# Optimization experiments

Measured on AMD Instinct MI355X. Metric: run time of the kernel, lower is better.

Reference implementation:

```python
import math
import jax
import jax.numpy as jnp
from jax import lax

D_MODEL = 1024
BATCH = 4
SEQ = 8192
DEPTH = 2

CTX_LEN = 256
GRID_W = 64
D_MIX = D_MODEL
D_FF = 4 * D_MODEL
N_MOD = 6
EPS = 1e-6

HY_WIDTH = D_MIX // 4
HY_ORDER = 2
HY_SHORT = 3
HY_EMB = 33
HY_BANDS = (HY_EMB - 1) // 2
HY_FFN = 64
HY_TARGET = 1e-2
HY_FAST_PCT = 0.3
HY_SLOW_PCT = 1.5
HY_COLS = (HY_ORDER + 1) * HY_WIDTH
HY_FILT_OUT = 2 * HY_ORDER * HY_WIDTH

RET_DK = 64
RET_DV = 64
RET_HEADS = (D_MIX // 4) // RET_DV
RET_CHUNK = 128
RET_COLS = RET_HEADS * (2 * RET_DK + 2 * RET_DV)

MLA_V = 64
MLA_HEADS = (D_MIX // 2) // MLA_V
MLA_NOPE = 64
MLA_ROPE = 32
MLA_QK = MLA_NOPE + MLA_ROPE
MLA_Q_LORA = D_MODEL // 4
MLA_KV_LORA = D_MODEL // 8
MLA_COLS = MLA_Q_LORA + MLA_KV_LORA + MLA_ROPE
ROPE_BASE = 10000.0
ATTN_BLOCK = 128

IN_COLS = HY_COLS + RET_COLS + MLA_COLS


def rms_norm(x, gain):
    xf = x.astype(jnp.float32)
    y = xf * lax.rsqrt(jnp.mean(xf * xf, axis=-1, keepdims=True) + EPS)
    return (y * gain.astype(jnp.float32)).astype(x.dtype)


def modulate(x, gain, shift, scale):
    return rms_norm(x, gain) * (1 + scale) + shift


def ada_terms(cond, w, b):
    m = jax.nn.silu(cond) @ w + b
    return jnp.split(m[..., None, :], N_MOD, axis=-1)


def squared_relu_mlp(h, w1, w2):
    return jnp.square(jax.nn.relu(h @ w1)) @ w2


def short_conv(u, w, b):
    L = u.shape[1]
    pad = HY_SHORT // 2
    up = jnp.pad(u, ((0, 0), (pad, pad), (0, 0)))
    out = b
    for j in range(HY_SHORT):
        out = out + up[:, j:j + L] * w[j]
    return out


def hyena_filter_spectrum(L, w1, b1, sin_freq, w2, b2, w3):
    f32 = jnp.float32
    t = jnp.linspace(0.0, 1.0, L, dtype=f32)[:, None]
    bands = jnp.linspace(1e-4, HY_BANDS - 1, HY_BANDS, dtype=f32)[None, :]
    ang = (2.0 * math.pi / L) * jnp.arange(L, dtype=f32)[:, None] * bands
    z = jnp.concatenate([t, jnp.cos(ang), -jnp.sin(ang)], axis=-1)
    h = jnp.sin(sin_freq[0] * (z @ w1 + b1))
    h = jnp.sin(sin_freq[1] * (h @ w2 + b2))
    h = (h @ w3).reshape(L, 2, HY_ORDER, HY_WIDTH)
    max_decay = math.log(HY_TARGET) / HY_FAST_PCT
    min_decay = math.log(HY_TARGET) / HY_SLOW_PCT
    deltas = jnp.abs(jnp.linspace(min_decay, max_decay, HY_WIDTH, dtype=f32))
    h = h * jnp.exp(-t[:, :, None, None] * deltas)
    fwd, bwd = h[:, 0], h[:, 1]
    kern = jnp.concatenate([(fwd[0] + bwd[0])[None], fwd[1:], jnp.zeros_like(fwd[:1]), bwd[1:][::-1]], axis=0)
    kern = kern / jnp.sum(jnp.abs(kern), axis=0, keepdims=True)
    return jnp.fft.rfft(kern, axis=0)


def long_conv(z, kf, bias):
    L = z.shape[1]
    zf = z.astype(jnp.float32)
    y = jnp.fft.irfft(jnp.fft.rfft(zf, n=2 * L, axis=1) * kf, n=2 * L, axis=1)[:, :L]
    return (y + zf * bias).astype(z.dtype)


def hyena_mixer(u, conv_w, conv_b, w1, b1, sin_freq, w2, b2, w3, bias):
    f32 = jnp.float32
    L = u.shape[1]
    u = short_conv(u, conv_w, conv_b)
    x1, x2, v = jnp.split(u, 3, axis=-1)
    kf = hyena_filter_spectrum(L, w1.astype(f32), b1.astype(f32), sin_freq.astype(f32),
                               w2.astype(f32), b2.astype(f32), w3.astype(f32))
    bias = bias.astype(f32)
    z = x1 * long_conv(v, kf[:, 0], bias[0])
    return x2 * long_conv(z, kf[:, 1], bias[1])


def retention_heads(cols):
    B, L, _ = cols.shape
    hk, hv = RET_HEADS * RET_DK, RET_HEADS * RET_DV
    q, k, v, g = jnp.split(cols, [hk, 2 * hk, 2 * hk + hv], axis=-1)
    to_heads = lambda a, d: a.reshape(B, L, RET_HEADS, d).transpose(0, 2, 1, 3)
    return to_heads(q, RET_DK), to_heads(k, RET_DK) * RET_DK ** -0.5, to_heads(v, RET_DV), g


def retention_final_state(k, v, log_gamma):
    L = k.shape[2]
    w = jnp.exp(log_gamma[:, None] * (L - 1 - jnp.arange(L, dtype=jnp.float32)))
    return jnp.einsum('bhld,bhle,hl->bhde', k.astype(jnp.float32), v.astype(jnp.float32), w)


def retention_chunkwise(q, k, v, log_gamma, s0):
    f32 = jnp.float32
    B, H, L, dk = q.shape
    dv = v.shape[-1]
    C = RET_CHUNK
    N = L // C
    qc = q.astype(f32).reshape(B, H, N, C, dk)
    kc = k.astype(f32).reshape(B, H, N, C, dk)
    vc = v.astype(f32).reshape(B, H, N, C, dv)
    pos = jnp.arange(C, dtype=f32)
    lg = log_gamma[:, None]
    diff = pos[:, None] - pos[None, :]
    decay = jnp.where(diff >= 0, jnp.exp(lg[:, :, None] * jnp.maximum(diff, 0.0)), 0.0)
    scores = jnp.einsum('bhncd,bhnmd->bhncm', qc, kc) * decay[:, None]
    inner = jnp.einsum('bhncm,bhnme->bhnce', scores, vc)
    zeta = jnp.exp(lg * (C - 1 - pos))
    xi = jnp.exp(lg * (pos + 1))
    chunk_kv = jnp.einsum('bhnmd,bhnme,hm->nbhde', kc, vc, zeta)
    g_chunk = jnp.exp(log_gamma * C)[:, None, None]

    def step(s, kv):
        return g_chunk * s + kv, s

    _, s_prev = lax.scan(step, s0.astype(f32), chunk_kv)
    cross = jnp.einsum('bhncd,nbhde,hc->bhnce', qc, s_prev, xi)
    return (inner + cross).reshape(B, H, L, dv)


def retention_bidir(q, k, v, lg_f, lg_b, s_f, s_b):
    flip = lambda a: jnp.flip(a, axis=2)
    out_f = retention_chunkwise(q, k, v, lg_f, s_f)
    out_b = flip(retention_chunkwise(flip(q), flip(k), flip(v), lg_b, s_b))
    return out_f + out_b


def retention_output(o, g):
    B, H, L, dv = o.shape
    o = o * lax.rsqrt(jnp.mean(o * o, axis=-1, keepdims=True) + EPS)
    o = o.transpose(0, 2, 1, 3).reshape(B, L, H * dv).astype(g.dtype)
    return jax.nn.silu(g) * o


def axial_rope_tables(L, dtype):
    f32 = jnp.float32
    rows = L // GRID_W
    row = jnp.repeat(jnp.arange(rows), GRID_W).astype(f32)
    col = jnp.tile(jnp.arange(GRID_W), rows).astype(f32)
    n_freq = MLA_ROPE // 4
    inv = ROPE_BASE ** (-jnp.arange(n_freq, dtype=f32) / n_freq)
    ang_r = row[:, None] * inv
    ang_c = col[:, None] * inv
    return tuple(a[:, None, :].astype(dtype) for a in
                 (jnp.cos(ang_r), jnp.sin(ang_r), jnp.cos(ang_c), jnp.sin(ang_c)))


def rotate(x, cos, sin):
    x1, x2 = jnp.split(x, 2, axis=-1)
    return jnp.concatenate([x1 * cos - x2 * sin, x1 * sin + x2 * cos], axis=-1)


def apply_axial_rope(x, cos_r, sin_r, cos_c, sin_c):
    xr, xc = jnp.split(x, 2, axis=-1)
    return jnp.concatenate([rotate(xr, cos_r, sin_r), rotate(xc, cos_c, sin_c)], axis=-1)


def mla_split(cols):
    return jnp.split(cols, [MLA_Q_LORA, MLA_Q_LORA + MLA_KV_LORA], axis=-1)


def mla_queries(c_q, q_norm_g, w_uq, rope):
    B, L, _ = c_q.shape
    q = (rms_norm(c_q, q_norm_g) @ w_uq).reshape(B, L, MLA_HEADS, MLA_QK)
    q_nope, q_rope = q[..., :MLA_NOPE], q[..., MLA_NOPE:]
    if rope is not None:
        q_rope = apply_axial_rope(q_rope, *rope)
    return jnp.concatenate([q_nope, q_rope], axis=-1) * MLA_QK ** -0.5


def mla_keys_values(c_kv, k_rope, kv_norm_g, w_ukv, rope):
    B, L, _ = c_kv.shape
    kv = (rms_norm(c_kv, kv_norm_g) @ w_ukv).reshape(B, L, MLA_HEADS, MLA_NOPE + MLA_V)
    k_nope, v = kv[..., :MLA_NOPE], kv[..., MLA_NOPE:]
    k_rope = k_rope[:, :, None, :]
    if rope is not None:
        k_rope = apply_axial_rope(k_rope, *rope)
    k = jnp.concatenate([k_nope, jnp.broadcast_to(k_rope, (B, L, MLA_HEADS, MLA_ROPE))], axis=-1)
    return k, v


def block_softmax_attention(q, k, v):
    B, Lq, H, dq = q.shape
    nb = Lq // ATTN_BLOCK
    qb = jnp.moveaxis(q.reshape(B, nb, ATTN_BLOCK, H, dq), 1, 0)

    def one_block(qi):
        s = jnp.einsum('bqhd,bkhd->bhqk', qi, k, preferred_element_type=jnp.float32)
        p = jax.nn.softmax(s, axis=-1).astype(v.dtype)
        return jnp.einsum('bhqk,bkhd->bqhd', p, v)

    o = lax.map(one_block, qb)
    return jnp.moveaxis(o, 0, 1).reshape(B, Lq, H * v.shape[-1])


def trunk_layer(x, xc, c, c_ctx, rope, p, last):
    f32 = jnp.float32
    sh1, sc1, ga1, sh2, sc2, ga2 = ada_terms(c, p['w_ada'], p['b_ada'])
    csh1, csc1, cga1, csh2, csc2, cga2 = ada_terms(c_ctx, p['w_ada'], p['b_ada'])

    u = modulate(x, p['norm1_g'], sh1, sc1) @ p['w_in']
    uc = modulate(xc, p['norm1_g'], csh1, csc1) @ p['w_in']
    u_hy, u_ret, u_mla = jnp.split(u, [HY_COLS, HY_COLS + RET_COLS], axis=-1)
    uc_hy, uc_ret, uc_mla = jnp.split(uc, [HY_COLS, HY_COLS + RET_COLS], axis=-1)
    hy_params = (p['hy_conv_w'], p['hy_conv_b'], p['hy_ffn_w1'], p['hy_ffn_b1'], p['hy_sin_freq'],
                 p['hy_ffn_w2'], p['hy_ffn_b2'], p['hy_ffn_w3'], p['hy_bias'])

    hy = hyena_mixer(u_hy, *hy_params)

    lg = jnp.log1p(-jnp.exp(p['ret_log_decay'].astype(f32)))
    q, k, v, g = retention_heads(u_ret)
    cq, ck, cv, cg = retention_heads(uc_ret)
    s_f = retention_final_state(ck, cv, lg[0])
    s_b = retention_final_state(jnp.flip(ck, axis=2), jnp.flip(cv, axis=2), lg[1])
    ret = retention_output(retention_bidir(q, k, v, lg[0], lg[1], s_f, s_b), g)

    lcq, lckv, lkr = mla_split(u_mla)
    ccq, cckv, ckr = mla_split(uc_mla)
    k_ctx, v_ctx = mla_keys_values(cckv, ckr, p['mla_kv_norm_g'], p['mla_w_ukv'], None)
    k_lat, v_lat = mla_keys_values(lckv, lkr, p['mla_kv_norm_g'], p['mla_w_ukv'], rope)
    q_lat = mla_queries(lcq, p['mla_q_norm_g'], p['mla_w_uq'], rope)
    att = block_softmax_attention(q_lat, jnp.concatenate([k_lat, k_ctx], axis=1),
                                  jnp.concatenate([v_lat, v_ctx], axis=1))

    x = x + ga1 * (jnp.concatenate([hy, ret, att], axis=-1) @ p['w_out'])
    x = x + ga2 * squared_relu_mlp(modulate(x, p['norm2_g'], sh2, sc2), p['mlp_w1'], p['mlp_w2'])

    if not last:
        hy_c = hyena_mixer(uc_hy, *hy_params)
        zero = jnp.zeros_like(s_f)
# ... rest of the reference not shown
```

## Files before the change

### kernel.hip

```cpp
#include <hip/hip_runtime.h>
#include <hip/hip_cooperative_groups.h>
namespace cg = cooperative_groups;

#ifndef MULTI_LAUNCH
#define MULTI_LAUNCH 0
#endif

#define DI __device__ __forceinline__
#define NI __device__ __noinline__
typedef unsigned short u16;
typedef short bf16x8 __attribute__((ext_vector_type(8)));
typedef float f32x16 __attribute__((ext_vector_type(16)));
typedef __bf16 bf2_t __attribute__((ext_vector_type(2)));
typedef unsigned u32x4 __attribute__((ext_vector_type(4)));
#define MFMA32(a, b, c) __builtin_amdgcn_mfma_f32_32x32x16_bf16((a), (b), (c), 0, 0, 0)

constexpr int NB = 4, SEQ = 8192, LCTX = 256, DM = 1024, DFF = 4096;
constexpr int TLAT = NB * SEQ;
constexpr int TALL = TLAT + NB * LCTX;
constexpr int NIN = 2208, NINP = 2304;
constexpr int LKEY = SEQ + LCTX;
constexpr int NCH = 66;
constexpr int SMEM_BYTES = 73728;
#ifndef SUBSEL
// ... 708 lines not shown
  part = wave_sum(part);
  __syncthreads();
  if ((n & 63) == 0) red[n >> 6] = part;
  __syncthreads();
  float inv = 1.f / (red[0] + red[1] + red[2] + red[3]);
  if (n == 0) { KC[256] = (f + bsum) * inv; KC[0] = 0.f; }
  else { KC[256 + n] = f * inv; KC[256 - n] = bsum * inv; }
  __syncthreads();
}

DI void phase_p3(const Params& p, int l, char* smem) {
  const int lane = tidx() & 63, r = lane & 31, h = lane >> 5;
  const int n_uq = (l == 0 ? 132 : 128) * 6, n_ukv = 132 * 8, n_r1 = 16 * NCH, n_ff = 512, n_fc = (l == 0 ? 512 : 0);
  const int total = n_uq + n_ukv + n_r1 + n_ff + n_fc;
  const char* wl = p.ws + OFF_W + (size_t)l * WL_SIZE;
  u16* Q = (u16*)(p.ws + OFF_Q);
  u16* KF = (u16*)(p.ws + OFF_KF);
  u16* VT = (u16*)(p.ws + OFF_VT);
  for (int it = blockIdx.x; it < total; it += gridDim.x) {
    int q = it;
    if (q < n_uq) {
      int mt = q / 6, nt = q - mt * 6;
      if (SUB_ON(0)) gemm_tile<true, false, false, 1>((const u16*)(p.ws + OFF_CQ), 256, (const u16*)(wl + WL_WUQ), 256, 256, mt * 256, nt * 128, nullptr, 0, smem,
        [&](int row, int col, float v, const float* rs) __attribute__((always_inline)) {
          const float qscale = 0.10206207261596577f * 1.4426950408889634f;
          v *= rs[row - mt * 256];
          if ((col % 96) >= 64) {
            int b, t, key, cond;
            row_info(row, b, t, key, cond);
            float vr = rope_apply((const float2*)(p.ws + OFF_ROPE), v, col & 31, t);
            if (row < TLAT) v = vr;
          }
          return v * qscale;
        },
        [&](int row, int col) __attribute__((always_inline)) -> u16* { return Q + (size_t)row * 768 + col; });
    } else if ((q -= n_uq) < n_ukv) {
      int mt = q >> 3, nt = q & 7;
      if (nt < 4) {
        if (SUB_ON(1)) gemm_tile<true, false, false, 1>((const u16*)(p.ws + OFF_CKV), 128, (const u16*)(wl + WL_WUKV), 128, 128, mt * 256, nt * 128, nullptr, 0, smem,
          [&](int row, int col, float v, const float* rs) __attribute__((always_inline)) { return v * rs[row - mt * 256]; },
          [&](int row, int col) __attribute__((always_inline)) -> u16* {
            int b, t, key, cond;
            row_info(row, b, t, key, cond);
            return KF + ((size_t)(b * 8 + (col >> 6)) * LKEY + key) * 96 + (col & 63);
          });
      } else {
        if (SUB_ON(1)) gemm_tile<true, true, true, 2>((const u16*)(p.ws + OFF_CKV), 128, (const u16*)(wl + WL_WUKV), 128, 128, mt * 256, nt * 128, nullptr, 0, smem,
          [&](int row, int col, float v, const float* rs) __attribute__((always_inline)) { return v * rs[row - mt * 256]; },
          [&](int row, int col) __attribute__((always_inline)) -> u16* {
            int b, t, key, cond;
            row_info(row, b, t, key, cond);
            return VT + ((size_t)(b * 8 + ((col - 512) >> 6)) * 64 + ((col - 512) & 63)) * LKEY + key;
          });
      }
    } else if ((q -= n_ukv) < n_r1) {
      int bh = q / NCH, ci = q - bh * NCH;
      if (SUB_ON(2)) ret_kv_item(p, l, bh >> 2, bh & 3, ci, smem);
    } else if ((q -= n_r1) < n_ff) {
      if (SUB_ON(3)) filt_fft_item(p, l, q >> 8, q & 255, smem);
    } else {
      q -= n_ff;
      if (SUB_ON(4)) filt_ctx_item(p, l, q >> 8, q & 255, smem);
    }
  }
}

DI void phase_scan(const Params& p, int l) {
  float* ST = (float*)(p.ws + OFF_ST);
  for (int idx = blockIdx.x * 256 + tidx(); idx < 2 * 16 * 4096; idx += gridDim.x * 256) {
    int dir = idx >> 16, bh = (idx >> 12) & 15, el = idx & 4095, hh = bh & 3;
    float* base = ST + (size_t)((dir * 16 + bh) * NCH) * 4096 + el;
    float lg = log1pf(-expf(p.in[I_RLD][l * 8 + dir * 4 + hh]));
    float gC = expf(lg * 128.f);
    float s = 0.f;
    if (dir == 0) {
      for (int ci = 0; ci < NCH; ci++) { float tmp = base[(size_t)ci * 4096]; base[(size_t)ci * 4096] = s; s = gC * s + tmp; }
    } else {
      for (int ci = 1; ci >= 0; ci--) { float tmp = base[(size_t)ci * 4096]; base[(size_t)ci * 4096] = s; s = gC * s + tmp; }
      for (int ci = NCH - 1; ci >= 2; ci--) { float tmp = base[(size_t)ci * 4096]; base[(size_t)ci * 4096] = s; s = gC * s + tmp; }
    }
  }
}

DI void attn_item(const Params& p, int b, int hh, int qrow0, int key0, int nkeys, char* smem) {
  u16* Ks = (u16*)smem;
  u16* Vs = Ks + 64 * 104;
  const u16* Q = (const u16*)(p.ws + OFF_Q);
  const u16* KF = (const u16*)(p.ws + OFF_KF);
  const u16* VT = (const u16*)(p.ws + OFF_VT);
  u16* MIX = (u16*)(p.ws + OFF_H);
  int tid_o = tidx();
  asm volatile("" : "+v"(tid_o));
  const int tid = tid_o, lane = tid & 63, wid = tid >> 6, r = lane & 31, h = lane >> 5;
  const int qrow = qrow0 + wid * 32 + r;
  bf16x8 qf[6];
#pragma unroll
  for (int ks = 0; ks < 6; ks++) qf[ks] = *(const bf16x8*)(Q + (size_t)qrow * 768 + hh * 96 + ks * 16 + h * 8);
  f32x16 o0, o1;
#pragma unroll
  for (int e = 0; e < 16; e++) { o0[e] = 0.f; o1[e] = 0.f; }
  float m = 0.f, lsum = 0.f;
  const u32x4* kbase = (const u32x4*)(KF + ((size_t)(b * 8 + hh) * LKEY + key0) * 96);
  const u16* vbase = VT + (size_t)(b * 8 + hh) * 64 * LKEY + key0;
  u32x4 rk[3], rv[2];
  const int nt = nkeys >> 6;
#define ATT_GLOAD(T)                                                                                                        \
  {                                                                                                                         \
    const int t_ = (T);                                                                                                     \
    _Pragma("unroll") for (int i = 0; i < 3; i++) rk[i] = kbase[(size_t)t_ * 768 + tid + 256 * i];                          \
    _Pragma("unroll") for (int i = 0; i < 2; i++) { int id = tid + 256 * i; rv[i] = *(const u32x4*)(vbase + (size_t)(id >> 3) * LKEY + t_ * 64 + (id & 7) * 8); } \
  }
#define ATT_LWRITE(T)                                                                                                       \
  {                                                                                                                         \
    u16* Kd = Ks + ((T) & 1) * (64 * 104 + 64 * 72);                                                                        \
    u16* Vd = Kd + 64 * 104;                                                                                                \
    _Pragma("unroll") for (int i = 0; i < 3; i++) { int id = tid + 256 * i; int kr = id / 12, c = id - kr * 12; *(u32x4*)(Kd + kr * 104 + c * 8) = rk[i]; } \
    _Pragma("unroll") for (int i = 0; i < 2; i++) { int id = tid + 256 * i; int c_ = id & 7; u16* vd_ = Vd + (id >> 3) * 72 + (c_ >> 1) * 16 + (c_ & 1) * 4; \
      *(uint2*)(vd_) = make_uint2(rv[i].x, rv[i].y); *(uint2*)(vd_ + 8) = make_uint2(rv[i].z, rv[i].w); } \
  }
  ATT_GLOAD(0)
  ATT_LWRITE(0)
  if (nt > 1) ATT_GLOAD(1)
  __syncthreads();
  for (int t = 0; t < nt; t++) {
    if (t + 1 < nt) {
      ATT_LWRITE(t + 1)
      if (t + 2 < nt) ATT_GLOAD(t + 2)
    }
    __builtin_amdgcn_sched_barrier(0);
    const u16* Kc = Ks + (t & 1) * (64 * 104 + 64 * 72);
    const u16* Vc = Kc + 64 * 104;
    f32x16 s0, s1;
#pragma unroll
    for (int e = 0; e < 16; e++) { s0[e] = 0.f; s1[e] = 0.f; }
    __builtin_amdgcn_s_setprio(1);
#pragma unroll
    for (int ks = 0; ks < 6; ks++) {
      bf16x8 k0 = *(const bf16x8*)(Kc + (r) * 104 + ks * 16 + h * 8);
      bf16x8 k1 = *(const bf16x8*)(Kc + (32 + r) * 104 + ks * 16 + h * 8);
      s0 = MFMA32(k0, qf[ks], s0);
      s1 = MFMA32(k1, qf[ks], s1);
    }
    __builtin_amdgcn_s_setprio(0);
    float mx = s0[0];
#pragma unroll
    for (int e = 0; e < 16; e++) { mx = fmaxf(mx, s0[e]); mx = fmaxf(mx, s1[e]); }
    mx = fmaxf(mx, __shfl_xor(mx, 32));
    float d = (t == 0 || mx - m > 8.f) ? (mx - m) : 0.f;
    if (__any(d != 0.f)) {
      float alpha = __builtin_amdgcn_exp2f(-d);
      lsum *= alpha;
#pragma unroll
      for (int e = 0; e < 16; e++) { o0[e] *= alpha; o1[e] *= alpha; }
      m += d;
    }
    float ps = 0.f;
#pragma unroll
    for (int e = 0; e < 16; e++) {
      s0[e] = __builtin_amdgcn_exp2f(s0[e] - m); ps += s0[e];
      s1[e] = __builtin_amdgcn_exp2f(s1[e] - m); ps += s1[e];
    }
    lsum += ps;
#pragma unroll
    for (int kt2 = 0; kt2 < 2; kt2++) {
#pragma unroll
      for (int sx = 0; sx < 2; sx++) {
        u32x4 pw;
        if (kt2 == 0) {
          pw.x = pack2(s0[8 * sx + 0], s0[8 * sx + 1]); pw.y = pack2(s0[8 * sx + 2], s0[8 * sx + 3]);
          pw.z = pack2(s0[8 * sx + 4], s0[8 * sx + 5]); pw.w = pack2(s0[8 * sx + 6], s0[8 * sx + 7]);
        } else {
          pw.x = pack2(s1[8 * sx + 0], s1[8 * sx + 1]); pw.y = pack2(s1[8 * sx + 2], s1[8 * sx + 3]);
          pw.z = pack2(s1[8 * sx + 4], s1[8 * sx + 5]); pw.w = pack2(s1[8 * sx + 6], s1[8 * sx + 7]);
        }
        bf16x8 pb = __builtin_bit_cast(bf16x8, pw);
        int kb = kt2 * 32 + 16 * sx + 8 * h;
        o0 = MFMA32(*(const bf16x8*)(Vc + (r) * 72 + kb), pb, o0);
        o1 = MFMA32(*(const bf16x8*)(Vc + (32 + r) * 72 + kb), pb, o1);
      }
    }
    __syncthreads();
  }
#undef ATT_LWRITE
#undef ATT_GLOAD
  lsum += __shfl_xor(lsum, 32);
  const float inv = 1.f / lsum;
  u16* dst = MIX + (size_t)qrow * 1024 + 512 + hh * 64;
#pragma unroll
  for (int g = 0; g < 4; g++) {
    int e = 8 * g + 4 * h;
    *(uint2*)(dst + e) = make_uint2(pack2(o0[4 * g] * inv, o0[4 * g + 1] * inv), pack2(o0[4 * g + 2] * inv, o0[4 * g + 3] * inv));
    *(uint2*)(dst + 32 + e) = make_uint2(pack2(o1[4 * g] * inv, o1[4 * g + 1] * inv), pack2(o1[4 * g + 2] * inv, o1[4 * g + 3] * inv));
  }
  __syncthreads();
}

DI void ret_out_item(const Params& p, int l, int b, int hh, int ci, char* smem) {
  const u16* RET = (const u16*)(p.ws + OFF_RET);
  const float* ST = (const float*)(p.ws + OFF_ST);
  u16* MIX = (u16*)(p.ws + OFF_H);
  u16* Qs = (u16*)smem;
  u16* Ks = Qs + 128 * 72;
  u16* Ps = Qs;
  u16* VsT = Ks + 128 * 72;
  u16* SfT = VsT + 64 * 136;
  u16* SbT = SfT + 64 * 72;
  float* dmk = (float*)(SbT + 64 * 72);
  int tid_o = tidx();
  asm volatile("" : "+v"(tid_o));
  const int tid = tid_o, lane = tid & 63, wid = tid >> 6, r = lane & 31, h = lane >> 5;
  float lgf, lgb;
  ret_gammas(p, l, hh, lgf, lgb);
  const int row0 = chunk_row0(b, ci);
  { int d = tid - 128; dmk[tid] = d > 0 ? __expf(lgf * (float)d) : (d < 0 ? __expf(lgb * (float)(-d)) : 2.f); }
#pragma unroll 2
  for (int i = 0; i < 4; i++) {
    int id = tid + 256 * i, m = id >> 3, dc = id & 7;
    const u16* rp = RET + (size_t)(row0 + m) * 1024 + hh * 64 + dc * 8;
    *(uint4*)(Qs + m * 72 + dc * 8) = *(const uint4*)(rp);
    *(uint4*)(Ks + m * 72 + dc * 8) = *(const uint4*)(rp + 256);
    u32x4 vv = *(const u32x4*)(rp + 512);
#pragma unroll
    for (int j = 0; j < 8; j++) VsT[(dc * 8 + j) * 136 + m] = bfu(vv, j);
  }
  const float* Sf = ST + ((size_t)((0 * 4 + b) * 4 + hh) * NCH + ci) * 4096;
  const float* Sb = ST + ((size_t)((1 * 4 + b) * 4 + hh) * NCH + ci) * 4096;
#pragma unroll 2
  for (int i = 0; i < 16; i++) {
    int id = tid + 256 * i, d = id >> 6, e = id & 63;
    SfT[e * 72 + d] = f2bf(Sf[id]);
    SbT[e * 72 + d] = f2bf(Sb[id]);
  }
  __syncthreads();
  const int cw = wid * 32;
  f32x16 in0, in1, sc[4];
  {
    f32x16 cf0, cf1, cb0, cb1;
#pragma unroll
    for (int e = 0; e < 16; e++) { cf0[e] = cf1[e] = cb0[e] = cb1[e] = 0.f; }
#pragma unroll
    for (int ks = 0; ks < 4; ks++) {
      bf16x8 qa = *(const bf16x8*)(Qs + (cw + r) * 72 + ks * 16 + h * 8);
      cf0 = MFMA32(qa, *(const bf16x8*)(SfT + (r) * 72 + ks * 16 + h * 8), cf0);
      cf1 = MFMA32(qa, *(const bf16x8*)(SfT + (32 + r) * 72 + ks * 16 + h * 8), cf1);
      cb0 = MFMA32(qa, *(const bf16x8*)(SbT + (r) * 72 + ks * 16 + h * 8), cb0);
      cb1 = MFMA32(qa, *(const bf16x8*)(SbT + (32 + r) * 72 + ks * 16 + h * 8), cb1);
    }
#pragma unroll
    for (int reg = 0; reg < 16; reg++) {
      int c = cw + crow(reg, h);
      float xf = __expf(lgf * (float)(c + 1)), xb = __expf(lgb * (float)(128 - c));
      in0[reg] = xf * cf0[reg] + xb * cb0[reg];
      in1[reg] = xf * cf1[reg] + xb * cb1[reg];
    }
  }
#pragma unroll
  for (int e = 0; e < 16; e++) { sc[0][e] = sc[1][e] = sc[2][e] = sc[3][e] = 0.f; }
#pragma unroll
  for (int ks = 0; ks < 4; ks++) {
    bf16x8 qa = *(const bf16x8*)(Qs + (cw + r) * 72 + ks * 16 + h * 8);
#pragma unroll
    for (int mt = 0; mt < 4; mt++) sc[mt] = MFMA32(qa, *(const bf16x8*)(Ks + (mt * 32 + r) * 72 + ks * 16 + h * 8), sc[mt]);
  }
  __syncthreads();
#pragma unroll
  for (int mt = 0; mt < 4; mt++)
#pragma unroll
    for (int reg = 0; reg < 16; reg++) {
      int c = cw + crow(reg, h), mm = mt * 32 + r;
      Ps[c * 136 + mm] = f2bf(sc[mt][reg] * dmk[c - mm + 128]);
      if ((reg & 3) == 3) __builtin_amdgcn_sched_barrier(0);
    }
  __syncthreads();
#pragma unroll
  for (int ks = 0; ks < 8; ks++) {
// ... 141 lines not shown
  u16* YT = (u16*)(p.ws + OFF_CQ);
  int tid_o = tidx();
  const int tid = tid_o;
  const float* cw = p.in[I_HCW] + l * 3 * 768;
  const float* cb = p.in[I_HCB] + l * 768;
  const int b0 = 2 * pair, b1 = b0 + 1;
  u16* y0 = YT + (size_t)(b0 * 256 + c) * SEQ;
  u16* y1 = YT + (size_t)(b1 * 256 + c) * SEQ;
  const float vw0 = cw[512 + c], vw1 = cw[768 + 512 + c], vw2 = cw[1536 + 512 + c], vbs = cb[512 + c];
  const u16* v0p = UT + (size_t)(b0 * 768 + 512 + c) * SEQ;
  const u16* v1p = UT + (size_t)(b1 * 768 + 512 + c) * SEQ;
  {
    const float w0 = cw[c], w1 = cw[768 + c], w2 = cw[1536 + c], bs = cb[c];
    const float bias0 = p.in[I_HBIAS][(l * 2 + 0) * 256 + c];
    const u16* u0 = UT + (size_t)(b0 * 768 + c) * SEQ;
    const u16* u1 = UT + (size_t)(b1 * 768 + c) * SEQ;
    hy_conv(X, TW, KS + (size_t)(0 * 256 + c) * 2 * 8192, KS + (size_t)(0 * 256 + c) * 2 * 8192 + 8192,
            [&](int j, float (&zr)[4], float (&zi)[4]) __attribute__((always_inline)) {
              sconv4(v0p, j, vw0, vw1, vw2, vbs, zr); sconv4(v1p, j, vw0, vw1, vw2, vbs, zi);
            },
            [&](int j, const float (&ya)[4], const float (&yb)[4]) __attribute__((always_inline)) {
              float va[4], vb[4], xa[4], xb[4];
              sconv4(v0p, j, vw0, vw1, vw2, vbs, va); sconv4(v1p, j, vw0, vw1, vw2, vbs, vb);
              sconv4(u0, j, w0, w1, w2, bs, xa); sconv4(u1, j, w0, w1, w2, bs, xb);
              *(uint2*)(y0 + 4 * j) = make_uint2(pack2(xa[0] * (ya[0] + va[0] * bias0), xa[1] * (ya[1] + va[1] * bias0)),
                                                 pack2(xa[2] * (ya[2] + va[2] * bias0), xa[3] * (ya[3] + va[3] * bias0)));
              *(uint2*)(y1 + 4 * j) = make_uint2(pack2(xb[0] * (yb[0] + vb[0] * bias0), xb[1] * (yb[1] + vb[1] * bias0)),
                                                 pack2(xb[2] * (yb[2] + vb[2] * bias0), xb[3] * (yb[3] + vb[3] * bias0)));
            }, tid);
  }
  {
    const int col = 256 + c;
    const float w0 = cw[col], w1 = cw[768 + col], w2 = cw[1536 + col], bs = cb[col];
    const float bias1 = p.in[I_HBIAS][(l * 2 + 1) * 256 + c];
    const u16* u0 = UT + (size_t)(b0 * 768 + col) * SEQ;
    const u16* u1 = UT + (size_t)(b1 * 768 + col) * SEQ;
    hy_conv(X, TW, KS + (size_t)(1 * 256 + c) * 2 * 8192, KS + (size_t)(1 * 256 + c) * 2 * 8192 + 8192,
            [&](int j, float (&zr)[4], float (&zi)[4]) __attribute__((always_inline)) { unpack4(y0 + 4 * j, zr); unpack4(y1 + 4 * j, zi); },
            [&](int j, const float (&ya)[4], const float (&yb)[4]) __attribute__((always_inline)) {
              float za[4], zb[4], xa[4], xb[4];
              unpack4(y0 + 4 * j, za); unpack4(y1 + 4 * j, zb);
              sconv4(u0, j, w0, w1, w2, bs, xa); sconv4(u1, j, w0, w1, w2, bs, xb);
              *(uint2*)(y0 + 4 * j) = make_uint2(pack2(xa[0] * (ya[0] + za[0] * bias1), xa[1] * (ya[1] + za[1] * bias1)),
                                                 pack2(xa[2] * (ya[2] + za[2] * bias1), xa[3] * (ya[3] + za[3] * bias1)));
              *(uint2*)(y1 + 4 * j) = make_uint2(pack2(xb[0] * (yb[0] + zb[0] * bias1), xb[1] * (yb[1] + zb[1] * bias1)),
                                                 pack2(xb[2] * (yb[2] + zb[2] * bias1), xb[3] * (yb[3] + zb[3] * bias1)));
            }, tid);
  }
}

DI void hyena_ctx_item(const Params& p, int l, int b, int c, char* smem) {
  float* k0s = (float*)smem;
  float* k1s = k0s + 512;
  float* vs = k1s + 512;
  float* zs = vs + 256;
  const float* KC = (const float*)(p.ws + OFF_KC);
  const u16* UTC = (const u16*)(p.ws + OFF_UTC);
  u16* MIX = (u16*)(p.ws + OFF_H);
  int tid_o = tidx();
  asm volatile("" : "+v"(tid_o));
  const int n = tid_o;
  const float* cw = p.in[I_HCW] + l * 3 * 768;
  const float* cb = p.in[I_HCB] + l * 768;
  k0s[n] = KC[(size_t)(0 * 256 + c) * 512 + n]; k0s[256 + n] = KC[(size_t)(0 * 256 + c) * 512 + 256 + n];
  k1s[n] = KC[(size_t)(1 * 256 + c) * 512 + n]; k1s[256 + n] = KC[(size_t)(1 * 256 + c) * 512 + 256 + n];
  float v = sconv_at(UTC + (size_t)(b * 768 + 512 + c) * LCTX, n, LCTX, cw[512 + c], cw[768 + 512 + c], cw[1536 + 512 + c], cb[512 + c]);
  float x1 = sconv_at(UTC + (size_t)(b * 768 + c) * LCTX, n, LCTX, cw[c], cw[768 + c], cw[1536 + c], cb[c]);
  float x2 = sconv_at(UTC + (size_t)(b * 768 + 256 + c) * LCTX, n, LCTX, cw[256 + c], cw[768 + 256 + c], cw[1536 + 256 + c], cb[256 + c]);
  vs[n] = v;
  __syncthreads();
  float a = 0.f;
  for (int s = 0; s < 256; s++) a += k0s[n - s + 256] * vs[s];
  float z = x1 * (a + v * p.in[I_HBIAS][(l * 2 + 0) * 256 + c]);
  zs[n] = z;
  __syncthreads();
  float a2 = 0.f;
  for (int s = 0; s < 256; s++) a2 += k1s[n - s + 256] * zs[s];
  float y = x2 * (a2 + z * p.in[I_HBIAS][(l * 2 + 1) * 256 + c]);
  MIX[(size_t)(TLAT + b * LCTX + n) * 1024 + c] = f2bf(y);
  __syncthreads();
}

DI void phase_p4(const Params& p, int l, char* smem, int submask = 15) {
  const int n_al = 2048, n_ac = (l == 0 ? 64 : 0), n_hy = 512, n_r3 = (l == 0 ? 16 * NCH : 16 * 64), n_hc = (l == 0 ? 1024 : 0);
  const int total = n_al + n_ac + n_hy + n_r3 + n_hc;
  for (int it = blockIdx.x; it < total; it += gridDim.x) {
    int q = it;
    if (q < n_al) {
      int b = q >> 9, hh = (q >> 6) & 7, qb = q & 63;
      if (SUB_ON(0) && (submask & 1)) attn_item(p, b, hh, b * SEQ + qb * 128, 0, LKEY, smem);
    } else if ((q -= n_al) < n_ac) {
      int b = q >> 4, hh = (q >> 1) & 7, qb = q & 1;
      if (SUB_ON(0) && (submask & 1)) attn_item(p, b, hh, TLAT + b * LCTX + qb * 128, SEQ, LCTX, smem);
    } else if ((q -= n_ac) < n_hy) {
      if (SUB_ON(1) && (submask & 2)) hyena_item(p, l, q >> 1, q & 1, smem);
    } else if ((q -= n_hy) < n_r3) {
      int bh, ci;
      if (l == 0) { bh = q / NCH; ci = q - bh * NCH; } else { bh = q >> 6; ci = 2 + (q & 63); }
      if (SUB_ON(2) && (submask & 4)) ret_out_item(p, l, bh >> 2, bh & 3, ci, smem);
    } else {
      q -= n_r3;
      if (SUB_ON(3) && (submask & 8)) hyena_ctx_item(p, l, q >> 8, q & 255, smem);
    }
  }
}

DI void phase_res_gemm(const Params& p, int l, int which  , char* smem) {
  const char* wl = p.ws + OFF_W + (size_t)l * WL_SIZE;
  const u16* A = (const u16*)(p.ws + (which == 1 ? OFF_H : OFF_ACT));
  const int K = which == 1 ? 1024 : 4096;
  const u16* Bt = (const u16*)(wl + (which == 1 ? WL_WOUT : WL_W2));
  const bool first = (l == 0 && which == 1);
  const float* mod = (const float*)(p.ws + OFF_MOD);
  float* XC = (float*)(p.ws + OFF_XC);
  const int n_lat = 128 * 8, n_split = (l == 0 ? 32 * 16 : 0);
  for (int it = blockIdx.x; it < n_lat + n_split; it += gridDim.x) {
    if (it < n_lat) {
      int mt = it >> 3, nt = it & 7;
      int m0 = mt * 256;
      const u16* at = nullptr;
      if (which == 1) at = (const u16*)(p.ws + OFF_CQ) + (size_t)((m0 >> 13) * 256) * SEQ + (m0 & 8191);
      const float* ga = mod + (size_t)(l * 5 + (m0 >> 13)) * 6144 + (which == 1 ? 2048 : 5120);
      const float* src = first ? p.in[I_X] : p.out;
      float* dst = p.out;
      gemm_tile<false, false, false, 3>(A, K, Bt, K, K, m0, nt * 128, at, 8, smem,
        [](int, int, float v, const float*) __attribute__((always_inline)) { return v; },
        [&](int row, int col, float4 a) __attribute__((always_inline)) {
          size_t idx = (size_t)row * 1024 + col;
          float4 x = *(const float4*)(src + idx), g = *(const float4*)(ga + col);
          *(float4*)(dst + idx) = make_float4(x.x + g.x * a.x, x.y + g.y * a.y, x.z + g.z * a.z, x.w + g.w * a.w);
        });
    } else {
      int q = it - n_lat;
      int tile = q >> 4, kc = q & 15;
      int mt = 128 + (tile >> 3), nt = tile & 7;
      int kchunk = K >> 4, k0 = kc * kchunk;
      const float* ga = mod + (size_t)(l * 5 + 4) * 6144 + (which == 1 ? 2048 : 5120);
      float* dst = XC - (size_t)TLAT * 1024;
      gemm_tile<false, false, false, 0>(A + k0, K, Bt + k0, K, kchunk, mt * 256, nt * 128, nullptr, 0, smem,
        [&](int bm, int bn, const f32x16& acc, const float*) __attribute__((always_inline)) {
          const int lz_ = tidx() & 63, r = lz_ & 31, h = lz_ >> 5;
          int col = bn + r;
          float g = ga[col];
#pragma unroll
          for (int reg = 0; reg < 16; reg++) unsafeAtomicAdd(dst + (size_t)(bm + crow(reg, h)) * 1024 + col, g * acc[reg]);
        }, [](int, int) __attribute__((always_inline)) -> u16* { return nullptr; });
    }
  }
}

DI void phase_mlp1(const Params& p, int l, char* smem) {
  const int lane = tidx() & 63, r = lane & 31, h = lane >> 5;
  const int nmt = (l == 0 ? 132 : 128);
  const u16* A = (const u16*)(p.ws + OFF_H);
  const u16* Bt = (const u16*)(p.ws + OFF_W + (size_t)l * WL_SIZE + WL_W1);
  u16* ACT = (u16*)(p.ws + OFF_ACT);
  const int total = nmt * 32;
  for (int it = blockIdx.x; it < total; it += gridDim.x) {
    int mt = it >> 5, nt = it & 31;
    gemm_tile<false, false, false, 1>(A, 1024, Bt, 1024, 1024, mt * 256, nt * 128, nullptr, 0, smem,
      [](int, int, float v, const float*) __attribute__((always_inline)) { float x = fmaxf(v, 0.f); return x * x; },
      [&](int row, int col) __attribute__((always_inline)) -> u16* { return ACT + (size_t)row * 4096 + col; });
  }
}

DI void phase_final(const Params& p) {
  const int lane = tidx() & 63, wid = tidx() >> 6;
  const float* g = p.in[I_FNG];
  for (int it = blockIdx.x; it < TLAT / 8; it += gridDim.x) {
    float* row = p.out + (size_t)(it * 8 + wid * 2) * 1024;
    float4 v[8];
    float ssq0 = 0.f, ssq1 = 0.f;
#pragma unroll
    for (int i = 0; i < 4; i++) { v[i] = *(const float4*)(row + i * 256 + lane * 4); v[4 + i] = *(const float4*)(row + 1024 + i * 256 + lane * 4); }
#pragma unroll
    for (int i = 0; i < 4; i++) {
// ... 151 lines not shown
```

Baseline: 5.909 ms.

## Process two 32-row query tiles per wave in attention to reuse K/V loads

Each attention work item now covers 256 query rows instead of 128, and each wave keeps two independent 32-row query tiles with their own softmax state. Every K and V fragment read from LDS feeds four MFMAs instead of two, and each K/V tile is staged into shared memory half as often. In exchange, accumulator and query register use roughly doubles, which may lower occupancy or cause spills. The grid also gets half as many attention items, which could worsen load balance within the phase.

```diff
diff --git a/kernel.hip b/kernel.hip
--- a/kernel.hip
+++ b/kernel.hip
@@ -814,9 +814,34 @@
   }
 }
 
+#define ATT_SOFTMAX(S0, S1, O0, O1, M, LS)                                                                                  \
+  {                                                                                                                         \
+    float mx = S0[0];                                                                                                       \
+    _Pragma("unroll") for (int e = 0; e < 16; e++) { mx = fmaxf(mx, S0[e]); mx = fmaxf(mx, S1[e]); }                        \
+    mx = fmaxf(mx, __shfl_xor(mx, 32));                                                                                     \
+    float d = (t == 0 || mx - M > 8.f) ? (mx - M) : 0.f;                                                                    \
+    if (__any(d != 0.f)) {                                                                                                  \
+      float alpha = __builtin_amdgcn_exp2f(-d);                                                                             \
+      LS *= alpha;                                                                                                          \
+      _Pragma("unroll") for (int e = 0; e < 16; e++) { O0[e] *= alpha; O1[e] *= alpha; }                                    \
+      M += d;                                                                                                               \
+    }                                                                                                                       \
+    float ps = 0.f;                                                                                                         \
+    _Pragma("unroll") for (int e = 0; e < 16; e++) {                                                                        \
+      S0[e] = __builtin_amdgcn_exp2f(S0[e] - M); ps += S0[e];                                                               \
+      S1[e] = __builtin_amdgcn_exp2f(S1[e] - M); ps += S1[e];                                                               \
+    }                                                                                                                       \
+    LS += ps;                                                                                                               \
+  }
+#define ATT_PACK(SV, SX, PB)                                                                                                \
+  {                                                                                                                         \
+    u32x4 pw_;                                                                                                              \
+    pw_.x = pack2(SV[8 * (SX) + 0], SV[8 * (SX) + 1]); pw_.y = pack2(SV[8 * (SX) + 2], SV[8 * (SX) + 3]);                   \
+    pw_.z = pack2(SV[8 * (SX) + 4], SV[8 * (SX) + 5]); pw_.w = pack2(SV[8 * (SX) + 6], SV[8 * (SX) + 7]);                   \
+    PB = __builtin_bit_cast(bf16x8, pw_);                                                                                   \
+  }
 DI void attn_item(const Params& p, int b, int hh, int qrow0, int key0, int nkeys, char* smem) {
   u16* Ks = (u16*)smem;
-  u16* Vs = Ks + 64 * 104;
   const u16* Q = (const u16*)(p.ws + OFF_Q);
   const u16* KF = (const u16*)(p.ws + OFF_KF);
   const u16* VT = (const u16*)(p.ws + OFF_VT);
@@ -824,14 +849,17 @@
   int tid_o = tidx();
   asm volatile("" : "+v"(tid_o));
   const int tid = tid_o, lane = tid & 63, wid = tid >> 6, r = lane & 31, h = lane >> 5;
-  const int qrow = qrow0 + wid * 32 + r;
-  bf16x8 qf[6];
-#pragma unroll
-  for (int ks = 0; ks < 6; ks++) qf[ks] = *(const bf16x8*)(Q + (size_t)qrow * 768 + hh * 96 + ks * 16 + h * 8);
-  f32x16 o0, o1;
-#pragma unroll
-  for (int e = 0; e < 16; e++) { o0[e] = 0.f; o1[e] = 0.f; }
-  float m = 0.f, lsum = 0.f;
+  const int qrowA = qrow0 + wid * 64 + r, qrowB = qrowA + 32;
+  bf16x8 qa[6], qb[6];
+#pragma unroll
+  for (int ks = 0; ks < 6; ks++) {
+    qa[ks] = *(const bf16x8*)(Q + (size_t)qrowA * 768 + hh * 96 + ks * 16 + h * 8);
+    qb[ks] = *(const bf16x8*)(Q + (size_t)qrowB * 768 + hh * 96 + ks * 16 + h * 8);
+  }
+  f32x16 oa0, oa1, ob0, ob1;
+#pragma unroll
+  for (int e = 0; e < 16; e++) { oa0[e] = 0.f; oa1[e] = 0.f; ob0[e] = 0.f; ob1[e] = 0.f; }
+  float ma = 0.f, la = 0.f, mb = 0.f, lb = 0.f;
   const u32x4* kbase = (const u32x4*)(KF + ((size_t)(b * 8 + hh) * LKEY + key0) * 96);
   const u16* vbase = VT + (size_t)(b * 8 + hh) * 64 * LKEY + key0;
   u32x4 rk[3], rv[2];
@@ -839,15 +867,17 @@
 #define ATT_GLOAD(T)                                                                                                        \
   {                                                                                                                         \
     const int t_ = (T);                                                                                                     \
-    _Pragma("unroll") for (int i = 0; i < 3; i++) rk[i] = kbase[(size_t)t_ * 768 + tid + 256 * i];                          \
-    _Pragma("unroll") for (int i = 0; i < 2; i++) { int id = tid + 256 * i; rv[i] = *(const u32x4*)(vbase + (size_t)(id >> 3) * LKEY + t_ * 64 + (id & 7) * 8); } \
+    const int tg_ = tidx();                                                                                                 \
+    _Pragma("unroll") for (int i = 0; i < 3; i++) rk[i] = kbase[(size_t)t_ * 768 + tg_ + 256 * i];                          \
+    _Pragma("unroll") for (int i = 0; i < 2; i++) { int id = tg_ + 256 * i; rv[i] = *(const u32x4*)(vbase + (size_t)(id >> 3) * LKEY + t_ * 64 + (id & 7) * 8); } \
   }
 #define ATT_LWRITE(T)                                                                                                       \
   {                                                                                                                         \
     u16* Kd = Ks + ((T) & 1) * (64 * 104 + 64 * 72);                                                                        \
     u16* Vd = Kd + 64 * 104;                                                                                                \
-    _Pragma("unroll") for (int i = 0; i < 3; i++) { int id = tid + 256 * i; int kr = id / 12, c = id - kr * 12; *(u32x4*)(Kd + kr * 104 + c * 8) = rk[i]; } \
-    _Pragma("unroll") for (int i = 0; i < 2; i++) { int id = tid + 256 * i; int c_ = id & 7; u16* vd_ = Vd + (id >> 3) * 72 + (c_ >> 1) * 16 + (c_ & 1) * 4; \
+    const int tw_ = tidx();                                                                                                 \
+    _Pragma("unroll") for (int i = 0; i < 3; i++) { int id = tw_ + 256 * i; int kr = id / 12, c = id - kr * 12; *(u32x4*)(Kd + kr * 104 + c * 8) = rk[i]; } \
+    _Pragma("unroll") for (int i = 0; i < 2; i++) { int id = tw_ + 256 * i; int c_ = id & 7; u16* vd_ = Vd + (id >> 3) * 72 + (c_ >> 1) * 16 + (c_ & 1) * 4; \
       *(uint2*)(vd_) = make_uint2(rv[i].x, rv[i].y); *(uint2*)(vd_ + 8) = make_uint2(rv[i].z, rv[i].w); } \
   }
   ATT_GLOAD(0)
@@ -862,67 +892,62 @@
     __builtin_amdgcn_sched_barrier(0);
     const u16* Kc = Ks + (t & 1) * (64 * 104 + 64 * 72);
     const u16* Vc = Kc + 64 * 104;
-    f32x16 s0, s1;
-#pragma unroll
-    for (int e = 0; e < 16; e++) { s0[e] = 0.f; s1[e] = 0.f; }
+    f32x16 sa0, sa1, sb0, sb1;
+#pragma unroll
+    for (int e = 0; e < 16; e++) { sa0[e] = 0.f; sa1[e] = 0.f; sb0[e] = 0.f; sb1[e] = 0.f; }
     __builtin_amdgcn_s_setprio(1);
 #pragma unroll
     for (int ks = 0; ks < 6; ks++) {
       bf16x8 k0 = *(const bf16x8*)(Kc + (r) * 104 + ks * 16 + h * 8);
       bf16x8 k1 = *(const bf16x8*)(Kc + (32 + r) * 104 + ks * 16 + h * 8);
-      s0 = MFMA32(k0, qf[ks], s0);
-      s1 = MFMA32(k1, qf[ks], s1);
+      sa0 = MFMA32(k0, qa[ks], sa0);
+      sa1 = MFMA32(k1, qa[ks], sa1);
+      sb0 = MFMA32(k0, qb[ks], sb0);
+      sb1 = MFMA32(k1, qb[ks], sb1);
     }
     __builtin_amdgcn_s_setprio(0);
-    float mx = s0[0];
-#pragma unroll
-    for (int e = 0; e < 16; e++) { mx = fmaxf(mx, s0[e]); mx = fmaxf(mx, s1[e]); }
-    mx = fmaxf(mx, __shfl_xor(mx, 32));
-    float d = (t == 0 || mx - m > 8.f) ? (mx - m) : 0.f;
-    if (__any(d != 0.f)) {
-      float alpha = __builtin_amdgcn_exp2f(-d);
-      lsum *= alpha;
-#pragma unroll
-      for (int e = 0; e < 16; e++) { o0[e] *= alpha; o1[e] *= alpha; }
-      m += d;
-    }
-    float ps = 0.f;
-#pragma unroll
-    for (int e = 0; e < 16; e++) {
-      s0[e] = __builtin_amdgcn_exp2f(s0[e] - m); ps += s0[e];
-      s1[e] = __builtin_amdgcn_exp2f(s1[e] - m); ps += s1[e];
-    }
-    lsum += ps;
+    ATT_SOFTMAX(sa0, sa1, oa0, oa1, ma, la)
+    ATT_SOFTMAX(sb0, sb1, ob0, ob1, mb, lb)
 #pragma unroll
     for (int kt2 = 0; kt2 < 2; kt2++) {
 #pragma unroll
       for (int sx = 0; sx < 2; sx++) {
-        u32x4 pw;
-        if (kt2 == 0) {
-          pw.x = pack2(s0[8 * sx + 0], s0[8 * sx + 1]); pw.y = pack2(s0[8 * sx + 2], s0[8 * sx + 3]);
-          pw.z = pack2(s0[8 * sx + 4], s0[8 * sx + 5]); pw.w = pack2(s0[8 * sx + 6], s0[8 * sx + 7]);
-        } else {
-          pw.x = pack2(s1[8 * sx + 0], s1[8 * sx + 1]); pw.y = pack2(s1[8 * sx + 2], s1[8 * sx + 3]);
-          pw.z = pack2(s1[8 * sx + 4], s1[8 * sx + 5]); pw.w = pack2(s1[8 * sx + 6], s1[8 * sx + 7]);
-        }
-        bf16x8 pb = __builtin_bit_cast(bf16x8, pw);
+        bf16x8 pa, pb;
+        if (kt2 == 0) { ATT_PACK(sa0, sx, pa) ATT_PACK(sb0, sx, pb) } else { ATT_PACK(sa1, sx, pa) ATT_PACK(sb1, sx, pb) }
         int kb = kt2 * 32 + 16 * sx + 8 * h;
-        o0 = MFMA32(*(const bf16x8*)(Vc + (r) * 72 + kb), pb, o0);
-        o1 = MFMA32(*(const bf16x8*)(Vc + (32 + r) * 72 + kb), pb, o1);
+        bf16x8 v0 = *(const bf16x8*)(Vc + (r) * 72 + kb);
+        bf16x8 v1 = *(const bf16x8*)(Vc + (32 + r) * 72 + kb);
+        oa0 = MFMA32(v0, pa, oa0);
+        oa1 = MFMA32(v1, pa, oa1);
+        ob0 = MFMA32(v0, pb, ob0);
+        ob1 = MFMA32(v1, pb, ob1);
       }
     }
     __syncthreads();
   }
 #undef ATT_LWRITE
 #undef ATT_GLOAD
-  lsum += __shfl_xor(lsum, 32);
-  const float inv = 1.f / lsum;
-  u16* dst = MIX + (size_t)qrow * 1024 + 512 + hh * 64;
-#pragma unroll
-  for (int g = 0; g < 4; g++) {
-    int e = 8 * g + 4 * h;
-    *(uint2*)(dst + e) = make_uint2(pack2(o0[4 * g] * inv, o0[4 * g + 1] * inv), pack2(o0[4 * g + 2] * inv, o0[4 * g + 3] * inv));
-    *(uint2*)(dst + 32 + e) = make_uint2(pack2(o1[4 * g] * inv, o1[4 * g + 1] * inv), pack2(o1[4 * g + 2] * inv, o1[4 * g + 3] * inv));
+  la += __shfl_xor(la, 32);
+  lb += __shfl_xor(lb, 32);
+  {
+    const float inv = 1.f / la;
+    u16* dst = MIX + (size_t)qrowA * 1024 + 512 + hh * 64;
+#pragma unroll
+    for (int g = 0; g < 4; g++) {
+      int e = 8 * g + 4 * h;
+      *(uint2*)(dst + e) = make_uint2(pack2(oa0[4 * g] * inv, oa0[4 * g + 1] * inv), pack2(oa0[4 * g + 2] * inv, oa0[4 * g + 3] * inv));
+      *(uint2*)(dst + 32 + e) = make_uint2(pack2(oa1[4 * g] * inv, oa1[4 * g + 1] * inv), pack2(oa1[4 * g + 2] * inv, oa1[4 * g + 3] * inv));
+    }
+  }
+  {
+    const float inv = 1.f / lb;
+    u16* dst = MIX + (size_t)qrowB * 1024 + 512 + hh * 64;
+#pragma unroll
+    for (int g = 0; g < 4; g++) {
+      int e = 8 * g + 4 * h;
+      *(uint2*)(dst + e) = make_uint2(pack2(ob0[4 * g] * inv, ob0[4 * g + 1] * inv), pack2(ob0[4 * g + 2] * inv, ob0[4 * g + 3] * inv));
+      *(uint2*)(dst + 32 + e) = make_uint2(pack2(ob1[4 * g] * inv, ob1[4 * g + 1] * inv), pack2(ob1[4 * g + 2] * inv, ob1[4 * g + 3] * inv));
+    }
   }
   __syncthreads();
 }
@@ -1230,16 +1255,16 @@
 }
 
 DI void phase_p4(const Params& p, int l, char* smem, int submask = 15) {
-  const int n_al = 2048, n_ac = (l == 0 ? 64 : 0), n_hy = 512, n_r3 = (l == 0 ? 16 * NCH : 16 * 64), n_hc = (l == 0 ? 1024 : 0);
+  const int n_al = 1024, n_ac = (l == 0 ? 32 : 0), n_hy = 512, n_r3 = (l == 0 ? 16 * NCH : 16 * 64), n_hc = (l == 0 ? 1024 : 0);
   const int total = n_al + n_ac + n_hy + n_r3 + n_hc;
   for (int it = blockIdx.x; it < total; it += gridDim.x) {
     int q = it;
     if (q < n_al) {
-      int b = q >> 9, hh = (q >> 6) & 7, qb = q & 63;
-      if (SUB_ON(0) && (submask & 1)) attn_item(p, b, hh, b * SEQ + qb * 128, 0, LKEY, smem);
+      int b = q >> 8, hh = (q >> 5) & 7, qb = q & 31;
+      if (SUB_ON(0) && (submask & 1)) attn_item(p, b, hh, b * SEQ + qb * 256, 0, LKEY, smem);
     } else if ((q -= n_al) < n_ac) {
-      int b = q >> 4, hh = (q >> 1) & 7, qb = q & 1;
-      if (SUB_ON(0) && (submask & 1)) attn_item(p, b, hh, TLAT + b * LCTX + qb * 128, SEQ, LCTX, smem);
+      int b = q >> 3, hh = q & 7;
+      if (SUB_ON(0) && (submask & 1)) attn_item(p, b, hh, TLAT + b * LCTX, SEQ, LCTX, smem);
     } else if ((q -= n_ac) < n_hy) {
       if (SUB_ON(1) && (submask & 2)) hyena_item(p, l, q >> 1, q & 1, smem);
     } else if ((q -= n_hy) < n_r3) {
```

Result: faster. 5.745 ms (-2.8%).
